# Kernel optimization log

Hardware: AMD Instinct MI355X
Metric: run time of the kernel (lower is better)

## Reference

```python
import jax
import jax.numpy as jnp
from jax import lax
import numpy as np

D_MODEL = 2048
BATCH = 32
SEQ = 256
DEPTH = 2
DEC_BATCH = 8
DEC_SEQ = 4096
PAST_LEN = 512

GRID_W = 64
HEAD_DIM = 64
A_HEADS = 12
A_KV_HEADS = 4
A_GROUP = A_HEADS // A_KV_HEADS
A_WIDTH = A_HEADS * HEAD_DIM
A_KV_WIDTH = A_KV_HEADS * HEAD_DIM
A_WINDOW = 128
A_BLOCK = 128
B_WIDTH = 512
HYENA_ORDER = 2
HYENA_BANDS = 16
HYENA_EMB = 1 + 2 * HYENA_BANDS
HYENA_HIDDEN = 64
SHORT_CONV = 3
C_HEADS = 12
C_WIDTH = C_HEADS * HEAD_DIM
NA_ROWS = 8
NA_COLS = 16
Q_BLOCK = 128
ROPE_BASE = 10000.0
EPS = 1e-6
NEG_INF = -1e30
N_BRANCH = 3
IN_SPLITS = (A_WIDTH, A_KV_WIDTH, A_KV_WIDTH, A_WIDTH, 3 * B_WIDTH, B_WIDTH, 3 * C_WIDTH, C_WIDTH, N_BRANCH * D_MODEL)
IN_WIDTH = sum(IN_SPLITS)
IN_OFFSETS = tuple(int(o) for o in np.cumsum(IN_SPLITS)[:-1])


F32 = jnp.float32


def rms_norm(x, w):
    xf = x.astype(F32)
    y = xf * lax.rsqrt(jnp.mean(xf * xf, axis=-1, keepdims=True) + EPS)
    return (y * w.astype(F32)).astype(x.dtype)


def axial_rope(L):
    t = jnp.arange(L)
    row = (t // GRID_W).astype(F32)
    col = (t % GRID_W).astype(F32)
    nf = HEAD_DIM // 4
    inv = jnp.power(ROPE_BASE, -jnp.arange(nf, dtype=F32) / nf)
    ang = jnp.concatenate([row[:, None] * inv[None], col[:, None] * inv[None]], axis=-1)
    return jnp.cos(ang), jnp.sin(ang)


def apply_rope(x, cos, sin):
    xf = x.astype(F32)
    half = HEAD_DIM // 2
    x1, x2 = xf[..., :half], xf[..., half:]
    c = cos[None, :, None, :]
    s = sin[None, :, None, :]
    return jnp.concatenate([x1 * c - x2 * s, x1 * s + x2 * c], axis=-1).astype(x.dtype)


def project(x, cond, p):
    mod = jnp.matmul(jax.nn.silu(cond), p["w_ada"]) + p["b_ada"]
    shift, scale, gate = jnp.split(mod, 3, axis=-1)
    h = rms_norm(x, p["norm_w"]) * (1 + scale) + shift
    u = jnp.matmul(h, p["w_in"])
    return jnp.split(u, list(IN_OFFSETS), axis=-1), gate


def context_attn(q, k, v, sink):
    Bn, S, Hk, G, dh = q.shape
    nb = S // Q_BLOCK
    scale = dh ** -0.5
    qb = jnp.moveaxis(q.reshape(Bn, nb, Q_BLOCK, Hk, G, dh), 1, 0)

    def block(qi):
        s = jnp.einsum('bqkgd,bskd->bkgqs', qi, k, preferred_element_type=F32) * scale
        if sink is not None:
            sk = jnp.broadcast_to(sink.astype(F32)[None, :, :, None, None], s.shape[:-1] + (1,))
            pr = jax.nn.softmax(jnp.concatenate([s, sk], axis=-1), axis=-1)[..., :S]
        else:
            pr = jax.nn.softmax(s, axis=-1)
        return jnp.einsum('bkgqs,bskd->bqkgd', pr.astype(v.dtype), v)

    o = lax.map(block, qb)
    return jnp.moveaxis(o, 0, 1).reshape(Bn, S, Hk * G * dh)


def window_attn_latent(q, k, v, ctx_k, ctx_v, sink):
    Bn, L, Hk, G, dh = q.shape
    P = ctx_k.shape[1]
    nb = L // A_BLOCK
    span = A_BLOCK + 2 * A_WINDOW
    scale = dh ** -0.5
    pad = ((0, 0), (A_WINDOW, A_WINDOW), (0, 0), (0, 0))
    kp = jnp.pad(k, pad)
    vp = jnp.pad(v, pad)
    qb = jnp.moveaxis(q.reshape(Bn, nb, A_BLOCK, Hk, G, dh), 1, 0)
    sink32 = sink.astype(F32)[None, :, :, None, None]

    def block(args):
        i, qi = args
        start = i * A_BLOCK
        kb = lax.dynamic_slice_in_dim(kp, start, span, axis=1)
        vb = lax.dynamic_slice_in_dim(vp, start, span, axis=1)
        qpos = start + jnp.arange(A_BLOCK)
        kpos = start - A_WINDOW + jnp.arange(span)
        valid = (jnp.abs(qpos[:, None] - kpos[None, :]) <= A_WINDOW) & (kpos >= 0)[None, :] & (kpos < L)[None, :]
        s_loc = jnp.einsum('bqkgd,bskd->bkgqs', qi, kb, preferred_element_type=F32) * scale
        s_loc = jnp.where(valid, s_loc, NEG_INF)
        s_ctx = jnp.einsum('bqkgd,bpkd->bkgqp', qi, ctx_k, preferred_element_type=F32) * scale
        sk = jnp.broadcast_to(sink32, s_loc.shape[:-1] + (1,))
        pr = jax.nn.softmax(jnp.concatenate([s_loc, s_ctx, sk], axis=-1), axis=-1).astype(v.dtype)
        return (jnp.einsum('bkgqs,bskd->bqkgd', pr[..., :span], vb)
                + jnp.einsum('bkgqp,bpkd->bqkgd', pr[..., span:span + P], ctx_v))

    o = lax.map(block, (jnp.arange(nb), qb))
    return jnp.moveaxis(o, 0, 1).reshape(Bn, L, Hk * G * dh)


def neighborhood_attn_latent(q, k, v, ctx_k, ctx_v, rpb):
    Bn, L, H, dh = q.shape
    rows = L // GRID_W
    kr = min(NA_ROWS, rows)
    n_nb = kr * NA_COLS
    scale = dh ** -0.5
    qg = jnp.moveaxis(q.reshape(Bn, rows, GRID_W, H, dh), 1, 0)
    kg = k.reshape(Bn, rows, GRID_W, H, dh)
    vg = v.reshape(Bn, rows, GRID_W, H, dh)
    col = jnp.arange(GRID_W)
    cstart = jnp.clip(col - NA_COLS // 2, 0, GRID_W - NA_COLS)
    col_idx = cstart[:, None] + jnp.arange(NA_COLS)[None, :]
    dcol = col_idx - col[:, None] + (NA_COLS - 1)
    rpb32 = rpb.astype(F32)

    def row_block(args):
        r, qr = args
        rstart = jnp.clip(r - NA_ROWS // 2, 0, rows - kr)
        kband = lax.dynamic_slice_in_dim(kg, rstart, kr, axis=1)
        vband = lax.dynamic_slice_in_dim(vg, rstart, kr, axis=1)
        kn = kband[:, :, col_idx]
        vn = vband[:, :, col_idx]
        drow = rstart + jnp.arange(kr) - r + (NA_ROWS - 1)
        bias = rpb32[:, drow[None, :, None], dcol[:, None, :]]
        s_nb = jnp.einsum('bwhd,brwjhd->bhwrj', qr, kn, preferred_element_type=F32) * scale + bias[None]
        s_nb = s_nb.reshape(Bn, H, GRID_W, n_nb)
        s_ctx = jnp.einsum('bwhd,bphd->bhwp', qr, ctx_k, preferred_element_type=F32) * scale
        pr = jax.nn.softmax(jnp.concatenate([s_nb, s_ctx], axis=-1), axis=-1).astype(v.dtype)
        p_nb = pr[..., :n_nb].reshape(Bn, H, GRID_W, kr, NA_COLS)
        return (jnp.einsum('bhwrj,brwjhd->bwhd', p_nb, vn)
                + jnp.einsum('bhwp,bphd->bwhd', pr[..., n_nb:], ctx_v))

    o = lax.map(row_block, (jnp.arange(rows), qg))
    return jnp.moveaxis(o, 0, 1).reshape(Bn, L, H * dh)


def hyena_spectrum(L, p):
    t = jnp.arange(L, dtype=F32) / L
    bands = 2.0 * jnp.pi * jnp.arange(1, HYENA_BANDS + 1, dtype=F32)
    ang = t[:, None] * bands[None, :]
    feats = jnp.concatenate([t[:, None], jnp.sin(ang), jnp.cos(ang)], axis=-1)
    freq = p["hy_freq"].astype(F32)
    z = jnp.sin(freq[0] * (feats @ p["hy_w1"].astype(F32) + p["hy_b1"].astype(F32)))
    z = jnp.sin(freq[1] * (z @ p["hy_w2"].astype(F32) + p["hy_b2"].astype(F32)))
    h = (z @ p["hy_w3"].astype(F32)).reshape(L, HYENA_ORDER, 2, B_WIDTH)
    h = h * jnp.exp(-jnp.abs(p["hy_decay"].astype(F32))[None] * t[:, None, None, None])
    fwd, bwd = h[:, :, 0], h[:, :, 1]
    two = jnp.concatenate([fwd, jnp.zeros((1, HYENA_ORDER, B_WIDTH), F32), bwd[:0:-1]], axis=0)
    return jnp.fft.rfft(two, axis=0)


def fft_conv(u, spec, skip):
    L = u.shape[1]
    uf = u.astype(F32)
    y = jnp.fft.irfft(jnp.fft.rfft(uf, n=2 * L, axis=1) * spec[None], n=2 * L, axis=1)[:, :L]
    return (y + uf * skip.astype(F32)).astype(u.dtype)


def short_conv(u, w, b):
    L = u.shape[1]
    half = SHORT_CONV // 2
    up = jnp.pad(u, ((0, 0), (half, SHORT_CONV - 1 - half), (0, 0)))
    y = b
    for j in range(SHORT_CONV):
        y = y + up[:, j:j + L] * w[j]
    return y


def hyena_mix(u, p):
    L = u.shape[1]
    spec = hyena_spectrum(L, p)
    u = short_conv(u, p["hy_conv_w"], p["hy_conv_b"])
    v, x1, x2 = jnp.split(u, 3, axis=-1)
    z = x1 * fft_conv(v, spec[:, 0], p["hy_skip"][0])
    return x2 * fft_conv(z, spec[:, 1], p["hy_skip"][1])


def merge_branches(ya, ag, yb, bg, yc, cg, mg, p):
    ga, gb, gc = jnp.split(mg, N_BRANCH, axis=-1)
    m = (jax.nn.sigmoid(ga) * jnp.matmul(ya * jax.nn.silu(ag), p["w_up_a"])
         + jax.nn.sigmoid(gb) * jnp.matmul(yb * jax.nn.silu(bg), p["w_up_b"])
         + jax.nn.sigmoid(gc) * jnp.matmul(yc * jax.nn.silu(cg), p["w_up_c"]))
    return jnp.matmul(m, p["w_out"])


def context_layer(x, cond, p):
    Bn, S, _ = x.shape
    (aq, ak, av, ag, bu, bg, cqkv, cg, mg), gate = project(x, cond, p)
    aq = aq.reshape(Bn, S, A_KV_HEADS, A_GROUP, HEAD_DIM)
    ak = ak.reshape(Bn, S, A_KV_HEADS, HEAD_DIM)
    av = av.reshape(Bn, S, A_KV_HEADS, HEAD_DIM)
    ya = context_attn(aq, ak, av, p["a_sink"].reshape(A_KV_HEADS, A_GROUP))
    yb = hyena_mix(bu, p)
    cq, ck, cv = jnp.split(cqkv, 3, axis=-1)
    cq = cq.reshape(Bn, S, C_HEADS, 1, HEAD_DIM)
    ck = ck.reshape(Bn, S, C_HEADS, HEAD_DIM)
    cv = cv.reshape(Bn, S, C_HEADS, HEAD_DIM)
    yc = context_attn(cq, ck, cv, None)
    out = merge_branches(ya, ag, yb, bg, yc, cg, mg, p)
    return x + gate * out, ak, av, ck, cv


def latent_layer(x, cond, ctx_ak, ctx_av, ctx_ck, ctx_cv, p):
    Bn, L, _ = x.shape
    (aq, ak, av, ag, bu, bg, cqkv, cg, mg), gate = project(x, cond, p)
    cos, sin = axial_rope(L)
    aq = apply_rope(aq.reshape(Bn, L, A_HEADS, HEAD_DIM), cos, sin).reshape(Bn, L, A_KV_HEADS, A_GROUP, HEAD_DIM)
    ak = apply_rope(ak.reshape(Bn, L, A_KV_HEADS, HEAD_DIM), cos, sin)
    av = av.reshape(Bn, L, A_KV_HEADS, HEAD_DIM)
    ya = window_attn_latent(aq, ak, av, ctx_ak, ctx_av, p["a_sink"].reshape(A_KV_HEADS, A_GROUP))
    yb = hyena_mix(bu, p)
    cq, ck, cv = jnp.split(cqkv, 3, axis=-1)
    cq = cq.reshape(Bn, L, C_HEADS, HEAD_DIM)
    ck = ck.reshape(Bn, L, C_HEADS, HEAD_DIM)
    cv = cv.reshape(Bn, L, C_HEADS, HEAD_DIM)
    yc = neighborhood_attn_latent(cq, ck, cv, ctx_ck, ctx_cv, p["c_rpb"])
    out = merge_branches(ya, ag, yb, bg, yc, cg, mg, p)
    return x + gate * out


def setup_inputs(seed: int = 0) -> dict:
    key = jax.random.key(seed)
    ks = jax.random.split(key, 32)

# ... rest of the reference not shown
```

## Files before the change

### kernel.hip

```cpp
#include <hip/hip_runtime.h>
#include <hip/hip_cooperative_groups.h>
#include <cstdio>
#include <cstdint>
namespace cg = cooperative_groups;

#define LAS __attribute__((address_space(3)))
typedef unsigned short bf16_t;
typedef short bf16x8 __attribute__((ext_vector_type(8)));
typedef float f32x4 __attribute__((ext_vector_type(4)));
typedef unsigned u32x4 __attribute__((ext_vector_type(4)));
typedef unsigned u32x2 __attribute__((ext_vector_type(2)));

constexpr int D = 2048, NCTXTOK = 8192, LLAT = 4096, LCTX = 256, PAST = 512;
constexpr int INW = 13312, U7W = 7168, MGW = 6144;
constexpr int NTHREADS = 512;
constexpr int LDS_BYTES = 131072;
constexpr size_t OUT_AK = 83886080ull, OUT_AV = 88080384ull, OUT_CK = 92274688ull, OUT_CV = 104857600ull;
constexpr size_t OFF_MOD = 4096;
constexpr size_t OFF_ROPE = OFF_MOD + 2ull * 9 * 6144 * 4;
constexpr size_t OFF_Z2 = OFF_ROPE + 8192;
constexpr size_t OFF_WTIN = OFF_Z2 + 2ull * 4352 * 64 * 4;
constexpr size_t OFF_WTUP = OFF_WTIN + 13312ull * 2048 * 2;
constexpr size_t OFF_WTOUT = OFF_WTUP + 2048ull * 2048 * 2;
constexpr size_t OFF_SPECL = OFF_WTOUT + 2048ull * 2048 * 2;
constexpr size_t OFF_SPECS = OFF_SPECL + 2ull * 512 * 8192 * 8;
constexpr size_t OFF_H = OFF_SPECS + 2ull * 512 * 512 * 8;
constexpr size_t OFF_U7 = OFF_H + 24576ull * 2048 * 2;
constexpr size_t OFF_MG = OFF_U7 + 24576ull * 7168 * 2;
constexpr size_t WS_END = OFF_MG + 24576ull * 6144 * 2;

struct Params { const float* in[29]; float* out; unsigned char* ws; };
enum { I_XP = 0, I_XS, I_C, I_CAK, I_CAV, I_CCK, I_CCV, I_CCTX, I_NW, I_WADA, I_BADA, I_WIN, I_SINK, I_HCW, I_HCB, I_HW1, I_HB1, I_HW2, I_HB2,
       I_HFREQ, I_HW3, I_HDEC, I_HSKIP, I_RPB, I_WUA, I_WUB, I_WUC, I_WOUT, I_FNW };

struct Chunk { int tok0, ntok, nctxb, lat_row0, latb0, nlatb; };
__device__ __forceinline__ Chunk get_chunk(int c) { Chunk k; if (c == 0) { k.tok0 = 0; k.ntok = 24576; k.nctxb = 32; k.lat_row0 = 8192; k.latb0 = 0; k.nlatb = 4; } else { k.tok0 = 24576; k.ntok = 16384; k.nctxb = 0; k.lat_row0 = 0; k.latb0 = 4; k.nlatb = 4; } return k; }
__device__ __forceinline__ int cond_of(int g) { return g < NCTXTOK ? 0 : 1 + ((g - NCTXTOK) >> 12); }

__device__ __forceinline__ unsigned cvt_pk_bf16(float lo, float hi) { unsigned r; asm volatile("v_cvt_pk_bf16_f32 %0, %1, %2" : "=v"(r) : "v"(lo), "v"(hi)); return r; }
__device__ __forceinline__ float bf_lo(unsigned u) { return __uint_as_float(u << 16); }
__device__ __forceinline__ float bf_hi(unsigned u) { return __uint_as_float(u & 0xffff0000u); }
__device__ __forceinline__ float bf2f(bf16_t b) { return __uint_as_float(((unsigned)b) << 16); }
__device__ __forceinline__ bf16_t f2bf(float f) { return (bf16_t)(cvt_pk_bf16(f, 0.f) & 0xffffu); }
__device__ __forceinline__ float wave_sum(float v) {
#pragma unroll
    for (int o = 1; o < 64; o <<= 1) v += __shfl_xor(v, o);
    return v;
}
__device__ __forceinline__ float sigmoidf_(float x) { return 1.f / (1.f + __expf(-x)); }

constexpr int BM = 256, BK = 64, HALF = 128, HTB = HALF * BK * 2;
__device__ __forceinline__ int lds_byte(int r, int c) { const int st = (r >> 4) * 2 + (c >> 5), rr = r & 15, cc = c & 31, ob = rr * 64 + cc * 2; return st * 1024 + (ob ^ (((ob >> 9) & 1) << 5)); }
__device__ __forceinline__ void stage_rc(int b, int& R, int& C) { const int st = b / 1024, sb = b % 1024, swz = sb ^ (((sb >> 9) & 1) << 5); R = (st >> 1) * 16 + swz / 64; C = (st & 1) * 32 + (swz % 64) / 2; }
__device__ __forceinline__ int perm32(int rho) { const int n = rho >> 4, i = rho & 15; return 8 * (i >> 2) + 4 * n + (i & 3); }

struct GSched { int nM, nN, ntile, G, c; };
template <int PER>
__device__ __forceinline__ bool gs_next(const GSched& S, int ui, int& pm, int& pn, int& br) {
    const int round = ui / PER; br = ui - round * PER;
    const long L = (long)round * S.G + S.c; if (L >= S.ntile) return false;
    int wgid = (int)L; { const int q = S.ntile / 8, r = S.ntile % 8, xcd = wgid % 8, off = wgid / 8; wgid = (xcd < r ? xcd * (q + 1) : r * (q + 1) + (xcd - r) * q) + off; }
    const int nig = 8 * S.nN, gid = wgid / nig, fm = gid * 8, gsz = (S.nM - fm) < 8 ? (S.nM - fm) : 8;
    pm = fm + ((wgid % nig) % gsz); pn = (wgid % nig) / gsz; return true;
}

template <int MODE>
__device__ __forceinline__ void gemm_phase(LAS unsigned char* lds, const Params& P, const int layer, const Chunk ck) {
    constexpr bool PERM = (MODE != 5);
    constexpr int PER = (MODE == 4) ? 3 : 1;
    int tid_ = threadIdx.x; asm volatile("" : "+v"(tid_));
    const int tid = tid_, wid = __builtin_amdgcn_readfirstlane(tid >> 6), lane = tid & 63, wr = wid >> 2, wc = wid & 3, fr = lane & 15, fq = lane >> 4;
    const char* Abase; const char* Bbase; unsigned lda, ldb; int nN;
// ... 74 lines not shown
                if (ck.tok0 + pm * BM < NCTXTOK) {
                    if (pn == 3) { kvo = P.out + OUT_AK; kvw = 256; kvc = colt - 768; }
                    else if (pn == 4) { kvo = P.out + OUT_AV; kvw = 256; kvc = colt - 1024; }
                    else if (pn >= 19 && pn < 22) { kvo = P.out + OUT_CK; kvw = 768; kvc = colt - 4864; }
                    else if (pn >= 22 && pn < 25) { kvo = P.out + OUT_CV; kvw = 768; kvc = colt - 5632; }
                }
#pragma unroll
                for (int ai = 0; ai < 2; ++ai)
#pragma unroll
                    for (int m = 0; m < 4; ++m) {
                        const int r = row0 + ai * HALF + m * 16;
#pragma unroll
                        for (int bj = 0; bj < 2; ++bj) {
                            const f32x4 v0 = acc[ai][bj][m][0], v1 = acc[ai][bj][m][1];
                            u32x4 w; w.x = cvt_pk_bf16(v0[0], v0[1]); w.y = cvt_pk_bf16(v0[2], v0[3]); w.z = cvt_pk_bf16(v1[0], v1[1]); w.w = cvt_pk_bf16(v1[2], v1[3]);
                            *(u32x4*)(dst + (size_t)r * ldd + bj * HALF) = w;
                            if (kvo) { const int g = ck.tok0 + r; const int bb = g >> 8, s = g & 255;
                                float* o = kvo + ((size_t)(bb * 2 + layer) * 256 + s) * kvw + kvc + bj * HALF;
                                *(f32x4*)o = v0; *(f32x4*)(o + 4) = v1; }
                        }
                    }
            } else if (MODE == 4) {
                const int colt = pn * BM + wc * 32 + 8 * fq;
                const bf16_t* mg = (const bf16_t*)(P.ws + OFF_MG);
                bf16_t* mo = (bf16_t*)(P.ws + OFF_H);
#pragma unroll
                for (int ai = 0; ai < 2; ++ai)
#pragma unroll
                    for (int m = 0; m < 4; ++m) {
                        const int r = row0 + ai * HALF + m * 16;
#pragma unroll
                        for (int bj = 0; bj < 2; ++bj) {
                            const int c0 = colt + bj * HALF;
                            const bf16_t* mr = mg + (size_t)r * MGW + c0;
                            float f[8];
                            if (br == 0) { const u32x4 ga = *(const u32x4*)mr, gb = *(const u32x4*)(mr + 2048);
#pragma unroll
                                for (int e = 0; e < 4; ++e) { f[2 * e] = (1.f + __expf(-bf_lo(gb[e]))) / (1.f + __expf(-bf_lo(ga[e]))); f[2 * e + 1] = (1.f + __expf(-bf_hi(gb[e]))) / (1.f + __expf(-bf_hi(ga[e]))); } }
                            else if (br == 1) { const u32x4 ga = *(const u32x4*)(mr + 2048), gb = *(const u32x4*)(mr + 4096);
#pragma unroll
                                for (int e = 0; e < 4; ++e) { f[2 * e] = (1.f + __expf(-bf_lo(gb[e]))) / (1.f + __expf(-bf_lo(ga[e]))); f[2 * e + 1] = (1.f + __expf(-bf_hi(gb[e]))) / (1.f + __expf(-bf_hi(ga[e]))); } }
                            else { const u32x4 ga = *(const u32x4*)(mr + 4096);
#pragma unroll
                                for (int e = 0; e < 4; ++e) { f[2 * e] = 1.f / (1.f + __expf(-bf_lo(ga[e]))); f[2 * e + 1] = 1.f / (1.f + __expf(-bf_hi(ga[e]))); } }
                            f32x4 v0 = acc[ai][bj][m][0], v1 = acc[ai][bj][m][1];
                            v0[0] *= f[0]; v0[1] *= f[1]; v0[2] *= f[2]; v0[3] *= f[3]; v1[0] *= f[4]; v1[1] *= f[5]; v1[2] *= f[6]; v1[3] *= f[7];
                            if (br == 2) { u32x4 w; w.x = cvt_pk_bf16(v0[0], v0[1]); w.y = cvt_pk_bf16(v0[2], v0[3]); w.z = cvt_pk_bf16(v1[0], v1[1]); w.w = cvt_pk_bf16(v1[2], v1[3]);
                                *(u32x4*)(mo + (size_t)r * D + c0) = w; v0 = (f32x4){0.f, 0.f, 0.f, 0.f}; v1 = v0; }
                            acc[ai][bj][m][0] = v0; acc[ai][bj][m][1] = v1;
                        }
                    }
            } else {
                const int colt = pn * BM + wc * 32 + 4 * fq;
#pragma unroll
                for (int ai = 0; ai < 2; ++ai)
#pragma unroll
                    for (int m = 0; m < 4; ++m) {
                        const int r = row0 + ai * HALF + m * 16; const int g = ck.tok0 + r;
                        const float* xo = (layer == 0) ? (g < NCTXTOK ? P.in[I_XP] + (size_t)g * D : P.in[I_XS] + (size_t)(g - NCTXTOK) * D) : P.out + (size_t)g * D;
                        float* yo = P.out + (size_t)g * D;
                        const float* gt = (const float*)(P.ws + OFF_MOD) + ((size_t)layer * 9 + cond_of(g)) * 6144 + 4096;
#pragma unroll
                        for (int bj = 0; bj < 2; ++bj)
#pragma unroll
                            for (int n = 0; n < 2; ++n) { const int c = colt + bj * HALF + n * 16;
                                const f32x4 xv = *(const f32x4*)(xo + c), gv = *(const f32x4*)(gt + c);
                                *(f32x4*)(yo + c) = xv + gv * acc[ai][bj][m][n]; }
                    }
            }
        }
        if (!has_next) break;
        if (MODE != 4) {
#pragma unroll
            for (int a = 0; a < 2; ++a)
#pragma unroll
                for (int b = 0; b < 2; ++b)
#pragma unroll
                    for (int m = 0; m < 4; ++m)
#pragma unroll
                        for (int n = 0; n < 2; ++n) acc[a][b][m][n] = (f32x4){0.f, 0.f, 0.f, 0.f};
        }
        pm = npm; pn = npn; br = nbr; cA = nA; cB = nB; nt = nnt; ++ui;
        if (wr == 1) PG8_BAR;
    }
    PG8_WAIT_V(0);
    PG8_BAR;
#undef PG8_SA
#undef PG8_SB
#undef PG8_STAGE
#undef PG8_LDA
// ... 127 lines not shown
        } else {
            const int j = it - 193, l = j / 68, tb = j % 68;
            const bool lng = tb < 64; const int t0 = lng ? tb * 64 : (tb - 64) * 64; const float invL = lng ? (1.f / 4096.f) : (1.f / 256.f);
            const int rowoff = l * 4352 + (lng ? 0 : 4096) + t0;
            float* feats = (float*)smem; float* z1 = feats + 64 * 33;
            for (int i = tid; i < 64 * 33; i += NTHREADS) { const int tl = i / 33, f = i % 33; const float t = (float)(t0 + tl) * invL;
                float v; if (f == 0) v = t; else if (f <= 16) v = sinpif(2.f * (float)f * t); else v = cospif(2.f * (float)(f - 16) * t); feats[i] = v; }
            __syncthreads();
            const int tl = tid >> 3, part = tid & 7;
            const float* w1 = P.in[I_HW1] + (size_t)l * 33 * 64; const float* b1 = P.in[I_HB1] + l * 64; const float* fr0 = P.in[I_HFREQ] + l * 128;
            for (int jj = 0; jj < 8; ++jj) { const int jo = part * 8 + jj; float a = b1[jo];
                for (int f = 0; f < 33; ++f) a += feats[tl * 33 + f] * w1[f * 64 + jo];
                z1[tl * 65 + jo] = sinf(fr0[jo] * a); }
            __syncthreads();
            const float* w2 = P.in[I_HW2] + (size_t)l * 64 * 64; const float* b2 = P.in[I_HB2] + l * 64; const float* fr1 = fr0 + 64;
            float* z2 = (float*)(P.ws + OFF_Z2);
            for (int jj = 0; jj < 8; ++jj) { const int jo = part * 8 + jj; float a = b2[jo];
                for (int f = 0; f < 64; ++f) a += z1[tl * 65 + f] * w2[f * 64 + jo];
                z2[(size_t)(rowoff + tl) * 64 + jo] = sinf(fr1[jo] * a); }
        }
    }
}

__device__ __forceinline__ void transpose_item(const float* W, int N, bf16_t* WT, int koff, int item, float* s, int tid) {
    const int nb = N / 128, kb = item / nb, nbk = item % nb, k0 = kb * 64, n0 = nbk * 128;
#pragma unroll
    for (int i = 0; i < 4; ++i) { const int kk = i * 16 + (tid >> 5), c4 = tid & 31; const f32x4 w = *(const f32x4*)(W + (size_t)(k0 + kk) * N + n0 + 4 * c4);
        float* d = s + kk * 129 + 4 * c4; d[0] = w[0]; d[1] = w[1]; d[2] = w[2]; d[3] = w[3]; }
    __syncthreads();
#pragma unroll
    for (int j = 0; j < 2; ++j) { const int n = (tid >> 3) + 64 * j, c8 = tid & 7; const float* q = s + (8 * c8) * 129 + n;
        u32x4 o; o.x = cvt_pk_bf16(q[0], q[129]); o.y = cvt_pk_bf16(q[2 * 129], q[3 * 129]); o.z = cvt_pk_bf16(q[4 * 129], q[5 * 129]); o.w = cvt_pk_bf16(q[6 * 129], q[7 * 129]);
        *(u32x4*)(WT + (size_t)(n0 + n) * 2048 + koff + k0 + 8 * c8) = o; }
    __syncthreads();
}

__device__ __forceinline__ void phase1(const Params& P, unsigned char* smem, const int layer, const int cidx, const Chunk ck) {
    int tid_ = threadIdx.x; asm volatile("" : "+v"(tid_));
    const int tid = tid_, lane = tid & 63, wave = tid >> 6;
    if (cidx == 0) {
        float2* data = (float2*)smem; float2* tw = (float2*)(smem + FFT_DATA_BYTES); float* w3s = (float*)(smem + FFT_DATA_BYTES + 32768);
        fft_init_tw(tw, tid);
        const float* z2 = (const float*)(P.ws + OFF_Z2) + (size_t)layer * 4352 * 64;
        const float* w3 = P.in[I_HW3] + (size_t)layer * 64 * 2048;
        const float* dec = P.in[I_HDEC] + layer * 2048;
        const float* skp = P.in[I_HSKIP] + layer * 1024;
        for (int it = blockIdx.x; it < 1024; it += gridDim.x) {
            const int o = it >> 9, c = it & 511;
            __syncthreads();
            if (tid < 128) { const int d = tid >> 6, j = tid & 63; w3s[tid] = w3[j * 2048 + o * 1024 + d * 512 + c]; }
            __syncthreads();
            const float df = fabsf(dec[o * 1024 + c]), db = fabsf(dec[o * 1024 + 512 + c]), sk = skp[o * 512 + c];
#pragma unroll 1
            for (int i = 0; i < 8; ++i) { const int t = tid + 512 * i; const f32x4* zr = (const f32x4*)(z2 + (size_t)t * 64);
                float af = 0.f, ab = 0.f;
#pragma unroll
                for (int j4 = 0; j4 < 16; ++j4) { const f32x4 z = zr[j4];
#pragma unroll
                    for (int e = 0; e < 4; ++e) { af += z[e] * w3s[j4 * 4 + e]; ab += z[e] * w3s[64 + j4 * 4 + e]; } }
                const float tt = (float)t * (1.f / 4096.f);
                af *= expf(-df * tt); ab *= expf(-db * tt);
                if (t == 0) { data[0] = make_float2(af + sk, 0.f); data[PHYS(4096)] = make_float2(0.f, 0.f); }
                else { data[PHYS(t)] = make_float2(af, 0.f); data[PHYS(8192 - t)] = make_float2(ab, 0.f); } }
            __syncthreads();
            fft_fwd_hi(data, tw, true, tid);
            fft_mid<false>(data, nullptr, (float2*)(P.ws + OFF_SPECL) + (size_t)(o * 512 + c) * 8192, 1.f / 8192.f, 0, tid);
        }
        for (int it = blockIdx.x; it < 64; it += gridDim.x) {
            const int o = it >> 5, c0 = (it & 31) * 16;
            __syncthreads();
            const int q = tid >> 5, ts = tid & 31, c = c0 + q;
            const float df = fabsf(dec[o * 1024 + c]), db = fabsf(dec[o * 1024 + 512 + c]), sk = skp[o * 512 + c];
#pragma unroll 1
            for (int i = 0; i < 8; ++i) { const int t = ts + 32 * i; const float* zr = z2 + (size_t)(4096 + t) * 64;
                float af = 0.f, ab = 0.f;
#pragma unroll 4
                for (int j = 0; j < 64; ++j) { const float z = zr[j]; af += z * w3[j * 2048 + o * 1024 + c]; ab += z * w3[j * 2048 + o * 1024 + 512 + c]; }
                const float tt = (float)t * (1.f / 256.f);
                af *= expf(-df * tt); ab *= expf(-db * tt);
                if (t == 0) { data[PHYS(q * 512)] = make_float2(af + sk, 0.f); data[PHYS(q * 512 + 256)] = make_float2(0.f, 0.f); }
                else { data[PHYS(q * 512 + t)] = make_float2(af, 0.f); data[PHYS(q * 512 + 512 - t)] = make_float2(ab, 0.f); } }
            __syncthreads();
            fft_fwd_hi(data, tw, false, tid);
            fft_mid<false>(data, nullptr, (float2*)(P.ws + OFF_SPECS) + (size_t)(o * 512 + c0) * 512, 1.f / 512.f, 0, tid);
        }
        __syncthreads();
        float* s = (float*)smem;
        for (int it = blockIdx.x; it < 4352; it += gridDim.x) {
            int r = it;
            if (r < 3328) { transpose_item(P.in[I_WIN] + (size_t)layer * 2048 * INW, INW, (bf16_t*)(P.ws + OFF_WTIN), 0, r, s, tid); continue; } r -= 3328;
            if (r < 512) { transpose_item(P.in[I_WOUT] + (size_t)layer * 2048 * 2048, 2048, (bf16_t*)(P.ws + OFF_WTOUT), 0, r, s, tid); continue; } r -= 512;
            if (r < 192) { transpose_item(P.in[I_WUA] + (size_t)layer * 768 * 2048, 2048, (bf16_t*)(P.ws + OFF_WTUP), 0, r, s, tid); continue; } r -= 192;
            if (r < 128) { transpose_item(P.in[I_WUB] + (size_t)layer * 512 * 2048, 2048, (bf16_t*)(P.ws + OFF_WTUP), 768, r, s, tid); continue; } r -= 128;
            transpose_item(P.in[I_WUC] + (size_t)layer * 768 * 2048, 2048, (bf16_t*)(P.ws + OFF_WTUP), 1280, r, s, tid);
        }
    }
    const float* nw = P.in[I_NW] + layer * D;
    for (int it = blockIdx.x; it < ck.ntok / 64; it += gridDim.x) {
#pragma unroll 1
        for (int i = 0; i < 8; ++i) {
            const int r = it * 64 + wave * 8 + i, g = ck.tok0 + r;
            const float* x = (layer == 0) ? (g < NCTXTOK ? P.in[I_XP] + (size_t)g * D : P.in[I_XS] + (size_t)(g - NCTXTOK) * D) : P.out + (size_t)g * D;
            const float* md = (const float*)(P.ws + OFF_MOD) + ((size_t)layer * 9 + cond_of(g)) * 6144;
            f32x4 v[8]; float ss = 0.f;
#pragma unroll
            for (int j = 0; j < 8; ++j) { v[j] = *(const f32x4*)(x + lane * 4 + 256 * j); ss += v[j][0] * v[j][0] + v[j][1] * v[j][1] + v[j][2] * v[j][2] + v[j][3] * v[j][3]; }
            const float rstd = rsqrtf(wave_sum(ss) * (1.f / D) + 1e-6f);
            bf16_t* h = (bf16_t*)(P.ws + OFF_H) + (size_t)r * D;
#pragma unroll
            for (int j = 0; j < 8; ++j) { const int k = lane * 4 + 256 * j; const f32x4 w = *(const f32x4*)(nw + k), sh = *(const f32x4*)(md + k), sc = *(const f32x4*)(md + 2048 + k);
                f32x4 y;
#pragma unroll
                for (int e = 0; e < 4; ++e) y[e] = v[j][e] * rstd * w[e] * (1.f + sc[e]) + sh[e];
                u32x2 o; o.x = cvt_pk_bf16(y[0], y[1]); o.y = cvt_pk_bf16(y[2], y[3]); *(u32x2*)(h + k) = o; }
        }
    }
}

__device__ __forceinline__ void hy_transpose_item(const Params& P, float* s, const int layer, const Chunk ck, int item, int tid) {
    const int tb = item >> 3, cb = item & 7, t0 = tb * 64;
    const int ctxrows = ck.nctxb * 256;
    const int Ls = (t0 < ctxrows) ? 256 : 4096; const int tin = (t0 < ctxrows) ? (t0 & 255) : ((t0 - ck.lat_row0) & 4095);
    const bool first = (tin == 0), lastb = (tin + 64 == Ls);
    const bf16_t* U = (const bf16_t*)(P.ws + OFF_U7);
    for (int idx = tid; idx < 66 * 32; idx += NTHREADS) { const int rr = idx >> 5, ch = idx & 31;
        const bool valid = !((rr == 0 && first) || (rr == 65 && lastb));
        u32x4 w = (u32x4){0u, 0u, 0u, 0u};
        if (valid) w = *(const u32x4*)(U + (size_t)(t0 - 1 + rr) * U7W + 2048 + cb * 256 + ch * 8);
        float* d = s + rr * 257 + ch * 8; d[0] = bf_lo(w.x); d[1] = bf_hi(w.x); d[2] = bf_lo(w.y); d[3] = bf_hi(w.y); d[4] = bf_lo(w.z); d[5] = bf_hi(w.z); d[6] = bf_lo(w.w); d[7] = bf_hi(w.w); }
    __syncthreads();
    const int tch = tid & 7;
#pragma unroll
    for (int j = 0; j < 4; ++j) {
        const int col = (tid >> 3) + 64 * j, cc = cb * 256 + col;
        float o[8];
        if (cb < 6) { const float* cw = P.in[I_HCW] + (size_t)layer * 3 * 1536; const float w0 = cw[cc], w1 = cw[1536 + cc], w2 = cw[3072 + cc], bb = P.in[I_HCB][layer * 1536 + cc];
#pragma unroll
// ... 148 lines not shown
            ATT_COMMIT(ti);
            __syncthreads();
            if (ti + 1 < ntiles) ATT_ISSUE(ti + 1);
            const bf16_t* Ks = KV + (ti & 1) * (2 * 64 * 72);
#pragma unroll
            for (int g = 0; g < NG; ++g) attn_tile<1>(S[g], Ks, Ks + 64 * 72, qf[g], rpbs, qrow[g], lt0 + (ti - nct) * 64, fr, fq);
        }
    } else {
        for (; ti < ntiles; ++ti) {
            ATT_COMMIT(ti);
            __syncthreads();
            if (ti + 1 < ntiles) ATT_ISSUE(ti + 1);
            const bf16_t* Ks = KV + (ti & 1) * (2 * 64 * 72);
#pragma unroll
            for (int g = 0; g < NG; ++g) attn_tile<2>(S[g], Ks, Ks + 64 * 72, qf[g], rpbs, qrow[g], lt0 + (ti - nct) * 64, fr, fq);
        }
    }
#undef ATT_ISSUE
#undef ATT_COMMIT
#pragma unroll
    for (int g = 0; g < NG; ++g) {
        float lsum = S[g].lsum;
        lsum += __shfl_xor(lsum, 16); lsum += __shfl_xor(lsum, 32);
        const float inv = 1.f / lsum;
        const int gcol = isA ? 1280 + hd[g] * 64 : 6400 + hd[g] * 64;
        bf16_t* gp = U + (size_t)(seq_row0 + qrow[g]) * U7W + gcol + fq * 4;
#pragma unroll
        for (int dt = 0; dt < 4; ++dt) { const u32x2 gw = *(const u32x2*)(gp + dt * 16);
            const float g0 = bf_lo(gw.x), g1 = bf_hi(gw.x), g2 = bf_lo(gw.y), g3 = bf_hi(gw.y);
            u32x2 ow; ow.x = cvt_pk_bf16(S[g].o[dt][0] * inv * g0 * sigmoidf_(g0), S[g].o[dt][1] * inv * g1 * sigmoidf_(g1)); ow.y = cvt_pk_bf16(S[g].o[dt][2] * inv * g2 * sigmoidf_(g2), S[g].o[dt][3] * inv * g3 * sigmoidf_(g3));
            *(u32x2*)(gp + dt * 16) = ow; }
    }
}

__device__ __forceinline__ void phase3a(const Params& P, unsigned char* smem, const int layer, const Chunk ck) {
    int tid_ = threadIdx.x; asm volatile("" : "+v"(tid_));
    const int tid = tid_;
    const int n_latC = ck.nlatb * 12 * 16, n_latA = ck.nlatb * 4 * 32, n_ctxC = ck.nctxb * 12, n_ctxA = ck.nctxb * 4 * 2;
    const int n_attn = n_latC + n_latA + n_ctxC + n_ctxA;
    const int n_tr = (ck.ntok / 64) * 8;
    for (int it = blockIdx.x; it < n_attn + n_tr; it += gridDim.x) {
        if (it < n_attn) {
            int r = it;
            if (r < n_latC) { const int b = ck.latb0 + r / 192; r %= 192; attn_item<2>(P, smem, layer, ck, 1, b, r >> 4, r & 15); }
            else if ((r -= n_latC) < n_latA) { const int b = ck.latb0 + r / 128; r %= 128; attn_item<3>(P, smem, layer, ck, 0, b, r >> 5, r & 31); }
            else if ((r -= n_latA) < n_ctxC) { attn_item<2>(P, smem, layer, ck, 3, r / 12, r % 12, 0); }
            else { r -= n_ctxC; attn_item<3>(P, smem, layer, ck, 2, r >> 3, (r >> 1) & 3, r & 1); }
// ... 67 lines not shown
__device__ __forceinline__ void phase_final(const Params& P) {
    int tid_ = threadIdx.x; asm volatile("" : "+v"(tid_));
    const int tid = tid_, lane = tid & 63, wave = tid >> 6;
    const float* fw = P.in[I_FNW];
    for (int it = blockIdx.x; it < 40960 / 8; it += gridDim.x) {
        const int g = it * 8 + wave; float* x = P.out + (size_t)g * D;
        f32x4 v[8]; float ss = 0.f;
#pragma unroll
        for (int j = 0; j < 8; ++j) { v[j] = *(const f32x4*)(x + lane * 4 + 256 * j); ss += v[j][0] * v[j][0] + v[j][1] * v[j][1] + v[j][2] * v[j][2] + v[j][3] * v[j][3]; }
        const float rstd = rsqrtf(wave_sum(ss) * (1.f / D) + 1e-6f);
#pragma unroll
        for (int j = 0; j < 8; ++j) { const int k = lane * 4 + 256 * j; const f32x4 w = *(const f32x4*)(fw + k); *(f32x4*)(x + k) = v[j] * rstd * w; }
    }
}

__global__ void __launch_bounds__(NTHREADS, 2) fwd_megakernel(Params P) {
    extern __shared__ __attribute__((aligned(16))) unsigned char smem[];
    cg::grid_group grid = cg::this_grid();
#ifndef PMASK
#define PMASK 0xff
#endif
    if (PMASK & 1) phase0(P, smem);
    grid.sync();
    for (int layer = 0; layer < 2; ++layer) {
        for (int c = 0; c < 2; ++c) {
            const Chunk ck = get_chunk(c);
            if (PMASK & 2) phase1(P, smem, layer, c, ck);
            grid.sync();
            if (PMASK & 4) gemm_phase<2>((LAS unsigned char*)smem, P, layer, ck);
            grid.sync();
            if (PMASK & 8) phase3a(P, smem, layer, ck);
            grid.sync();
            if (PMASK & 16) phase3b(P, smem, layer, ck);
            grid.sync();
            if (PMASK & 32) gemm_phase<4>((LAS unsigned char*)smem, P, layer, ck);
            grid.sync();
            if (PMASK & 64) gemm_phase<5>((LAS unsigned char*)smem, P, layer, ck);
            grid.sync();
        }
    }
    if (PMASK & 128) phase_final(P);
}

extern "C" void kernel_launch(void* const* d_in, const int* in_sizes, int n_in, void* d_out, int out_size, void* d_ws, size_t ws_size, hipStream_t stream) {
    static int grid_blocks = 0;
    if (grid_blocks == 0) {
// ... 19 lines not shown
```

Measured before the change: 9.562 ms.

## Precompute Hyena filters in new phase, per-wave transposes, batched epilogue loads, rcp sigmoid

Moves the Hyena implicit-filter projection (z2·w3 with decay and skip) out of the per-layer FFT loop into a new phase0b. It computes all filters for both layers once, with w3 staged in shared memory and 64 accumulators per thread, and writes them to new workspace buffers that the FFT stage then just loads. The weight transpose now runs one small 64x32 tile per wave with no block barriers. The gate and residual GEMM epilogues batch their global loads ahead of use and hoist the per-tile gate vector, and RMSNorm handles two rows per iteration with the norm and modulation coefficients hoisted. Divisions in sigmoid and softmax normalisation become hardware reciprocals. This adds a grid sync and more workspace, changes precision slightly, and raises register pressure in phase0b.

```diff
diff --git a/kernel.hip b/kernel.hip
--- a/kernel.hip
+++ b/kernel.hip
@@ -27,7 +27,9 @@
 constexpr size_t OFF_H = OFF_SPECS + 2ull * 512 * 512 * 8;
 constexpr size_t OFF_U7 = OFF_H + 24576ull * 2048 * 2;
 constexpr size_t OFF_MG = OFF_U7 + 24576ull * 7168 * 2;
-constexpr size_t WS_END = OFF_MG + 24576ull * 6144 * 2;
+constexpr size_t OFF_HFL = OFF_MG + 24576ull * 6144 * 2;
+constexpr size_t OFF_HFS = OFF_HFL + 2ull * 2 * 512 * 2 * 4096 * 4;
+constexpr size_t WS_END = OFF_HFS + 2ull * 2 * 512 * 2 * 256 * 4;
 
 struct Params { const float* in[29]; float* out; unsigned char* ws; };
 enum { I_XP = 0, I_XS, I_C, I_CAK, I_CAV, I_CCK, I_CCV, I_CCTX, I_NW, I_WADA, I_BADA, I_WIN, I_SINK, I_HCW, I_HCB, I_HW1, I_HB1, I_HW2, I_HB2,
@@ -47,7 +49,7 @@
     for (int o = 1; o < 64; o <<= 1) v += __shfl_xor(v, o);
     return v;
 }
-__device__ __forceinline__ float sigmoidf_(float x) { return 1.f / (1.f + __expf(-x)); }
+__device__ __forceinline__ float sigmoidf_(float x) { return __builtin_amdgcn_rcpf(1.f + __expf(-x)); }
 
 constexpr int BM = 256, BK = 64, HALF = 128, HTB = HALF * BK * 2;
 __device__ __forceinline__ int lds_byte(int r, int c) { const int st = (r >> 4) * 2 + (c >> 5), rr = r & 15, cc = c & 31, ob = rr * 64 + cc * 2; return st * 1024 + (ob ^ (((ob >> 9) & 1) << 5)); }
@@ -168,27 +170,31 @@
                     }
             } else if (MODE == 4) {
                 const int colt = pn * BM + wc * 32 + 8 * fq;
-                const bf16_t* mg = (const bf16_t*)(P.ws + OFF_MG);
+                const bf16_t* mg = (const bf16_t*)(P.ws + OFF_MG) + (br == 0 ? 0 : (br == 1 ? 2048 : 4096));
                 bf16_t* mo = (bf16_t*)(P.ws + OFF_H);
 #pragma unroll
                 for (int ai = 0; ai < 2; ++ai)
 #pragma unroll
-                    for (int m = 0; m < 4; ++m) {
+                  for (int mh = 0; mh < 2; ++mh) {
+                    u32x4 ga[2][2], gb[2][2];
+#pragma unroll
+                    for (int ml = 0; ml < 2; ++ml)
+#pragma unroll
+                        for (int bj = 0; bj < 2; ++bj) { const bf16_t* mr = mg + (size_t)(row0 + ai * HALF + (mh * 2 + ml) * 16) * MGW + colt + bj * HALF;
+                            ga[ml][bj] = *(const u32x4*)mr; if (br != 2) gb[ml][bj] = *(const u32x4*)(mr + 2048); }
+#pragma unroll
+                    for (int ml = 0; ml < 2; ++ml) {
+                        const int m = mh * 2 + ml;
                         const int r = row0 + ai * HALF + m * 16;
 #pragma unroll
                         for (int bj = 0; bj < 2; ++bj) {
                             const int c0 = colt + bj * HALF;
-                            const bf16_t* mr = mg + (size_t)r * MGW + c0;
                             float f[8];
-                            if (br == 0) { const u32x4 ga = *(const u32x4*)mr, gb = *(const u32x4*)(mr + 2048);
-#pragma unroll
-                                for (int e = 0; e < 4; ++e) { f[2 * e] = (1.f + __expf(-bf_lo(gb[e]))) / (1.f + __expf(-bf_lo(ga[e]))); f[2 * e + 1] = (1.f + __expf(-bf_hi(gb[e]))) / (1.f + __expf(-bf_hi(ga[e]))); } }
-                            else if (br == 1) { const u32x4 ga = *(const u32x4*)(mr + 2048), gb = *(const u32x4*)(mr + 4096);
-#pragma unroll
-                                for (int e = 0; e < 4; ++e) { f[2 * e] = (1.f + __expf(-bf_lo(gb[e]))) / (1.f + __expf(-bf_lo(ga[e]))); f[2 * e + 1] = (1.f + __expf(-bf_hi(gb[e]))) / (1.f + __expf(-bf_hi(ga[e]))); } }
-                            else { const u32x4 ga = *(const u32x4*)(mr + 4096);
-#pragma unroll
-                                for (int e = 0; e < 4; ++e) { f[2 * e] = 1.f / (1.f + __expf(-bf_lo(ga[e]))); f[2 * e + 1] = 1.f / (1.f + __expf(-bf_hi(ga[e]))); } }
+#pragma unroll
+                            for (int e = 0; e < 4; ++e) {
+                                const float d0 = __builtin_amdgcn_rcpf(1.f + __expf(-bf_lo(ga[ml][bj][e]))), d1 = __builtin_amdgcn_rcpf(1.f + __expf(-bf_hi(ga[ml][bj][e])));
+                                if (br != 2) { f[2 * e] = (1.f + __expf(-bf_lo(gb[ml][bj][e]))) * d0; f[2 * e + 1] = (1.f + __expf(-bf_hi(gb[ml][bj][e]))) * d1; }
+                                else { f[2 * e] = d0; f[2 * e + 1] = d1; } }
                             f32x4 v0 = acc[ai][bj][m][0], v1 = acc[ai][bj][m][1];
                             v0[0] *= f[0]; v0[1] *= f[1]; v0[2] *= f[2]; v0[3] *= f[3]; v1[0] *= f[4]; v1[1] *= f[5]; v1[2] *= f[6]; v1[3] *= f[7];
                             if (br == 2) { u32x4 w; w.x = cvt_pk_bf16(v0[0], v0[1]); w.y = cvt_pk_bf16(v0[2], v0[3]); w.z = cvt_pk_bf16(v1[0], v1[1]); w.w = cvt_pk_bf16(v1[2], v1[3]);
@@ -196,22 +202,34 @@
                             acc[ai][bj][m][0] = v0; acc[ai][bj][m][1] = v1;
                         }
                     }
+                  }
             } else {
                 const int colt = pn * BM + wc * 32 + 4 * fq;
+                const int g0 = ck.tok0 + pm * BM;
+                const float* gt = (const float*)(P.ws + OFF_MOD) + ((size_t)layer * 9 + cond_of(g0)) * 6144 + 4096 + colt;
+                f32x4 gv[2][2];
+#pragma unroll
+                for (int bj = 0; bj < 2; ++bj)
+#pragma unroll
+                    for (int n = 0; n < 2; ++n) gv[bj][n] = *(const f32x4*)(gt + bj * HALF + n * 16);
 #pragma unroll
                 for (int ai = 0; ai < 2; ++ai)
 #pragma unroll
-                    for (int m = 0; m < 4; ++m) {
-                        const int r = row0 + ai * HALF + m * 16; const int g = ck.tok0 + r;
-                        const float* xo = (layer == 0) ? (g < NCTXTOK ? P.in[I_XP] + (size_t)g * D : P.in[I_XS] + (size_t)(g - NCTXTOK) * D) : P.out + (size_t)g * D;
-                        float* yo = P.out + (size_t)g * D;
-                        const float* gt = (const float*)(P.ws + OFF_MOD) + ((size_t)layer * 9 + cond_of(g)) * 6144 + 4096;
-#pragma unroll
-                        for (int bj = 0; bj < 2; ++bj)
-#pragma unroll
-                            for (int n = 0; n < 2; ++n) { const int c = colt + bj * HALF + n * 16;
-                                const f32x4 xv = *(const f32x4*)(xo + c), gv = *(const f32x4*)(gt + c);
-                                *(f32x4*)(yo + c) = xv + gv * acc[ai][bj][m][n]; }
+                    for (int mh = 0; mh < 2; ++mh) {
+                        f32x4 xv[2][2][2];
+#pragma unroll
+                        for (int ml = 0; ml < 2; ++ml) { const int g = ck.tok0 + row0 + ai * HALF + (mh * 2 + ml) * 16;
+                            const float* xo = (layer == 0) ? (g < NCTXTOK ? P.in[I_XP] + (size_t)g * D : P.in[I_XS] + (size_t)(g - NCTXTOK) * D) : P.out + (size_t)g * D;
+#pragma unroll
+                            for (int bj = 0; bj < 2; ++bj)
+#pragma unroll
+                                for (int n = 0; n < 2; ++n) xv[ml][bj][n] = *(const f32x4*)(xo + colt + bj * HALF + n * 16); }
+#pragma unroll
+                        for (int ml = 0; ml < 2; ++ml) { const int m = mh * 2 + ml; const int g = ck.tok0 + row0 + ai * HALF + m * 16; float* yo = P.out + (size_t)g * D + colt;
+#pragma unroll
+                            for (int bj = 0; bj < 2; ++bj)
+#pragma unroll
+                                for (int n = 0; n < 2; ++n) *(f32x4*)(yo + bj * HALF + n * 16) = xv[ml][bj][n] + gv[bj][n] * acc[ai][bj][m][n]; }
                     }
             }
         }
@@ -385,46 +403,75 @@
     }
 }
 
-__device__ __forceinline__ void transpose_item(const float* W, int N, bf16_t* WT, int koff, int item, float* s, int tid) {
-    const int nb = N / 128, kb = item / nb, nbk = item % nb, k0 = kb * 64, n0 = nbk * 128;
-#pragma unroll
-    for (int i = 0; i < 4; ++i) { const int kk = i * 16 + (tid >> 5), c4 = tid & 31; const f32x4 w = *(const f32x4*)(W + (size_t)(k0 + kk) * N + n0 + 4 * c4);
-        float* d = s + kk * 129 + 4 * c4; d[0] = w[0]; d[1] = w[1]; d[2] = w[2]; d[3] = w[3]; }
-    __syncthreads();
-#pragma unroll
-    for (int j = 0; j < 2; ++j) { const int n = (tid >> 3) + 64 * j, c8 = tid & 7; const float* q = s + (8 * c8) * 129 + n;
-        u32x4 o; o.x = cvt_pk_bf16(q[0], q[129]); o.y = cvt_pk_bf16(q[2 * 129], q[3 * 129]); o.z = cvt_pk_bf16(q[4 * 129], q[5 * 129]); o.w = cvt_pk_bf16(q[6 * 129], q[7 * 129]);
-        *(u32x4*)(WT + (size_t)(n0 + n) * 2048 + koff + k0 + 8 * c8) = o; }
-    __syncthreads();
+
+__device__ __forceinline__ void phase0b(const Params& P, unsigned char* smem) {
+    int tid_ = threadIdx.x; asm volatile("" : "+v"(tid_));
+    const int tid = tid_;
+    float* w3s = (float*)smem;
+    for (int it = blockIdx.x; it < 2 * 2 * 16 * 9; it += gridDim.x) {
+        const int tb = it % 9, cg = (it / 9) & 15, o = (it / 144) & 1, l = it / 288;
+        const bool lng = tb < 8;
+        __syncthreads();
+        const float* w3 = P.in[I_HW3] + (size_t)l * 64 * 2048;
+        for (int i = tid; i < 4096; i += NTHREADS) { const int j = i >> 6, cc = i & 63; w3s[i] = w3[j * 2048 + o * 1024 + (cc >> 5) * 512 + cg * 32 + (cc & 31)]; }
+        __syncthreads();
+        if (lng || tid < 256) {
+            const int t = lng ? tb * 512 + tid : tid;
+            const float tt = lng ? (float)t * (1.f / 4096.f) : (float)t * (1.f / 256.f);
+            const f32x4* zr = (const f32x4*)((const float*)(P.ws + OFF_Z2) + ((size_t)l * 4352 + (lng ? t : 4096 + t)) * 64);
+            float acc[64];
+#pragma unroll
+            for (int cc = 0; cc < 64; ++cc) acc[cc] = 0.f;
+#pragma unroll 1
+            for (int j4 = 0; j4 < 16; ++j4) { const f32x4 z = zr[j4];
+#pragma unroll
+                for (int e = 0; e < 4; ++e) { const f32x4* wr = (const f32x4*)(w3s + (j4 * 4 + e) * 64);
+#pragma unroll
+                    for (int c4 = 0; c4 < 16; ++c4) { const f32x4 w = wr[c4]; acc[4 * c4] += z[e] * w[0]; acc[4 * c4 + 1] += z[e] * w[1]; acc[4 * c4 + 2] += z[e] * w[2]; acc[4 * c4 + 3] += z[e] * w[3]; } } }
+            const float* dec = P.in[I_HDEC] + l * 2048 + o * 1024;
+            const float* skp = P.in[I_HSKIP] + l * 1024 + o * 512;
+#pragma unroll
+            for (int cc = 0; cc < 64; ++cc) { const int d = cc >> 5, c = cg * 32 + (cc & 31);
+                float v = acc[cc] * expf(-fabsf(dec[d * 512 + c]) * tt);
+                if (d == 0 && t == 0) v += skp[c];
+                const size_t fi = (((size_t)(l * 2 + o) * 512 + c) * 2 + d);
+                if (lng) ((float*)(P.ws + OFF_HFL))[fi * 4096 + t] = v; else ((float*)(P.ws + OFF_HFS))[fi * 256 + t] = v; }
+        }
+    }
+}
+
+__device__ __forceinline__ void transpose_item(const float* W, int N, bf16_t* WT, int koff, int item, float* scr, int lane) {
+    const int nblk = N / 32, kb = item / nblk, nb = item % nblk, k0 = 64 * kb, n0 = 32 * nb;
+    float v[32];
+#pragma unroll
+    for (int i = 0; i < 32; ++i) { const int kk = 2 * i + (lane >> 5); v[i] = W[(size_t)(k0 + kk) * N + n0 + (lane & 31)]; }
+#pragma unroll
+    for (int i = 0; i < 32; ++i) { const int kk = 2 * i + (lane >> 5); scr[kk * 33 + (lane & 31)] = v[i]; }
+    asm volatile("s_waitcnt lgkmcnt(0)" ::: "memory");
+    const int c = lane & 7;
+#pragma unroll
+    for (int j = 0; j < 4; ++j) { const int n = (lane >> 3) + 8 * j; const float* q = scr + (8 * c) * 33 + n;
+        u32x4 o; o.x = cvt_pk_bf16(q[0], q[33]); o.y = cvt_pk_bf16(q[2 * 33], q[3 * 33]); o.z = cvt_pk_bf16(q[4 * 33], q[5 * 33]); o.w = cvt_pk_bf16(q[6 * 33], q[7 * 33]);
+        *(u32x4*)(WT + (size_t)(n0 + n) * 2048 + koff + k0 + 8 * c) = o; }
+    asm volatile("s_waitcnt lgkmcnt(0)" ::: "memory");
 }
 
 __device__ __forceinline__ void phase1(const Params& P, unsigned char* smem, const int layer, const int cidx, const Chunk ck) {
     int tid_ = threadIdx.x; asm volatile("" : "+v"(tid_));
     const int tid = tid_, lane = tid & 63, wave = tid >> 6;
     if (cidx == 0) {
-        float2* data = (float2*)smem; float2* tw = (float2*)(smem + FFT_DATA_BYTES); float* w3s = (float*)(smem + FFT_DATA_BYTES + 32768);
+        float2* data = (float2*)smem; float2* tw = (float2*)(smem + FFT_DATA_BYTES);
         fft_init_tw(tw, tid);
-        const float* z2 = (const float*)(P.ws + OFF_Z2) + (size_t)layer * 4352 * 64;
-        const float* w3 = P.in[I_HW3] + (size_t)layer * 64 * 2048;
-        const float* dec = P.in[I_HDEC] + layer * 2048;
-        const float* skp = P.in[I_HSKIP] + layer * 1024;
         for (int it = blockIdx.x; it < 1024; it += gridDim.x) {
             const int o = it >> 9, c = it & 511;
             __syncthreads();
-            if (tid < 128) { const int d = tid >> 6, j = tid & 63; w3s[tid] = w3[j * 2048 + o * 1024 + d * 512 + c]; }
-            __syncthreads();
-            const float df = fabsf(dec[o * 1024 + c]), db = fabsf(dec[o * 1024 + 512 + c]), sk = skp[o * 512 + c];
-#pragma unroll 1
-            for (int i = 0; i < 8; ++i) { const int t = tid + 512 * i; const f32x4* zr = (const f32x4*)(z2 + (size_t)t * 64);
-                float af = 0.f, ab = 0.f;
-#pragma unroll
-                for (int j4 = 0; j4 < 16; ++j4) { const f32x4 z = zr[j4];
-#pragma unroll
-                    for (int e = 0; e < 4; ++e) { af += z[e] * w3s[j4 * 4 + e]; ab += z[e] * w3s[64 + j4 * 4 + e]; } }
-                const float tt = (float)t * (1.f / 4096.f);
-                af *= expf(-df * tt); ab *= expf(-db * tt);
-                if (t == 0) { data[0] = make_float2(af + sk, 0.f); data[PHYS(4096)] = make_float2(0.f, 0.f); }
-                else { data[PHYS(t)] = make_float2(af, 0.f); data[PHYS(8192 - t)] = make_float2(ab, 0.f); } }
+            const float* hf = (const float*)(P.ws + OFF_HFL) + ((size_t)(layer * 2 + o) * 512 + c) * 2 * 4096;
+            const int t0 = tid * 8;
+            const f32x4 f0 = *(const f32x4*)(hf + t0), f1 = *(const f32x4*)(hf + t0 + 4), b0 = *(const f32x4*)(hf + 4096 + t0), b1 = *(const f32x4*)(hf + 4096 + t0 + 4);
+#pragma unroll
+            for (int e = 0; e < 8; ++e) { const int t = t0 + e; const float fv = e < 4 ? f0[e] : f1[e - 4], bv = e < 4 ? b0[e] : b1[e - 4];
+                data[PHYS(t)] = make_float2(fv, 0.f);
+                if (t == 0) data[PHYS(4096)] = make_float2(0.f, 0.f); else data[PHYS(8192 - t)] = make_float2(bv, 0.f); }
             __syncthreads();
             fft_fwd_hi(data, tw, true, tid);
             fft_mid<false>(data, nullptr, (float2*)(P.ws + OFF_SPECL) + (size_t)(o * 512 + c) * 8192, 1.f / 8192.f, 0, tid);
@@ -432,50 +479,52 @@
         for (int it = blockIdx.x; it < 64; it += gridDim.x) {
             const int o = it >> 5, c0 = (it & 31) * 16;
             __syncthreads();
-            const int q = tid >> 5, ts = tid & 31, c = c0 + q;
-            const float df = fabsf(dec[o * 1024 + c]), db = fabsf(dec[o * 1024 + 512 + c]), sk = skp[o * 512 + c];
-#pragma unroll 1
-            for (int i = 0; i < 8; ++i) { const int t = ts + 32 * i; const float* zr = z2 + (size_t)(4096 + t) * 64;
-                float af = 0.f, ab = 0.f;
-#pragma unroll 4
-                for (int j = 0; j < 64; ++j) { const float z = zr[j]; af += z * w3[j * 2048 + o * 1024 + c]; ab += z * w3[j * 2048 + o * 1024 + 512 + c]; }
-                const float tt = (float)t * (1.f / 256.f);
-                af *= expf(-df * tt); ab *= expf(-db * tt);
-                if (t == 0) { data[PHYS(q * 512)] = make_float2(af + sk, 0.f); data[PHYS(q * 512 + 256)] = make_float2(0.f, 0.f); }
-                else { data[PHYS(q * 512 + t)] = make_float2(af, 0.f); data[PHYS(q * 512 + 512 - t)] = make_float2(ab, 0.f); } }
+            const int q = tid >> 5, t0 = (tid & 31) * 8, c = c0 + q;
+            const float* hf = (const float*)(P.ws + OFF_HFS) + ((size_t)(layer * 2 + o) * 512 + c) * 2 * 256;
+            const f32x4 f0 = *(const f32x4*)(hf + t0), f1 = *(const f32x4*)(hf + t0 + 4), b0 = *(const f32x4*)(hf + 256 + t0), b1 = *(const f32x4*)(hf + 256 + t0 + 4);
+#pragma unroll
+            for (int e = 0; e < 8; ++e) { const int t = t0 + e; const float fv = e < 4 ? f0[e] : f1[e - 4], bv = e < 4 ? b0[e] : b1[e - 4];
+                data[PHYS(q * 512 + t)] = make_float2(fv, 0.f);
+                if (t == 0) data[PHYS(q * 512 + 256)] = make_float2(0.f, 0.f); else data[PHYS(q * 512 + 512 - t)] = make_float2(bv, 0.f); }
             __syncthreads();
             fft_fwd_hi(data, tw, false, tid);
             fft_mid<false>(data, nullptr, (float2*)(P.ws + OFF_SPECS) + (size_t)(o * 512 + c0) * 512, 1.f / 512.f, 0, tid);
         }
         __syncthreads();
-        float* s = (float*)smem;
-        for (int it = blockIdx.x; it < 4352; it += gridDim.x) {
+        float* scr = (float*)smem + wave * (64 * 33);
+        const int gw = blockIdx.x * 8 + wave, NGW = gridDim.x * 8;
+        for (int it = gw; it < 17408; it += NGW) {
             int r = it;
-            if (r < 3328) { transpose_item(P.in[I_WIN] + (size_t)layer * 2048 * INW, INW, (bf16_t*)(P.ws + OFF_WTIN), 0, r, s, tid); continue; } r -= 3328;
-            if (r < 512) { transpose_item(P.in[I_WOUT] + (size_t)layer * 2048 * 2048, 2048, (bf16_t*)(P.ws + OFF_WTOUT), 0, r, s, tid); continue; } r -= 512;
-            if (r < 192) { transpose_item(P.in[I_WUA] + (size_t)layer * 768 * 2048, 2048, (bf16_t*)(P.ws + OFF_WTUP), 0, r, s, tid); continue; } r -= 192;
-            if (r < 128) { transpose_item(P.in[I_WUB] + (size_t)layer * 512 * 2048, 2048, (bf16_t*)(P.ws + OFF_WTUP), 768, r, s, tid); continue; } r -= 128;
-            transpose_item(P.in[I_WUC] + (size_t)layer * 768 * 2048, 2048, (bf16_t*)(P.ws + OFF_WTUP), 1280, r, s, tid);
+            if (r < 13312) { transpose_item(P.in[I_WIN] + (size_t)layer * 2048 * INW, INW, (bf16_t*)(P.ws + OFF_WTIN), 0, r, scr, lane); continue; } r -= 13312;
+            if (r < 2048) { transpose_item(P.in[I_WOUT] + (size_t)layer * 2048 * 2048, 2048, (bf16_t*)(P.ws + OFF_WTOUT), 0, r, scr, lane); continue; } r -= 2048;
+            if (r < 768) { transpose_item(P.in[I_WUA] + (size_t)layer * 768 * 2048, 2048, (bf16_t*)(P.ws + OFF_WTUP), 0, r, scr, lane); continue; } r -= 768;
+            if (r < 512) { transpose_item(P.in[I_WUB] + (size_t)layer * 512 * 2048, 2048, (bf16_t*)(P.ws + OFF_WTUP), 768, r, scr, lane); continue; } r -= 512;
+            transpose_item(P.in[I_WUC] + (size_t)layer * 768 * 2048, 2048, (bf16_t*)(P.ws + OFF_WTUP), 1280, r, scr, lane);
         }
     }
     const float* nw = P.in[I_NW] + layer * D;
     for (int it = blockIdx.x; it < ck.ntok / 64; it += gridDim.x) {
+        const int g0 = ck.tok0 + it * 64;
+        const float* md = (const float*)(P.ws + OFF_MOD) + ((size_t)layer * 9 + cond_of(g0)) * 6144;
+        f32x4 ma[8], mb[8];
+#pragma unroll
+        for (int j = 0; j < 8; ++j) { const int k = lane * 4 + 256 * j; const f32x4 w = *(const f32x4*)(nw + k), sc = *(const f32x4*)(md + 2048 + k); mb[j] = *(const f32x4*)(md + k); ma[j] = w * (1.f + sc); }
 #pragma unroll 1
-        for (int i = 0; i < 8; ++i) {
-            const int r = it * 64 + wave * 8 + i, g = ck.tok0 + r;
+        for (int i = 0; i < 4; ++i) {
+            const int r = it * 64 + wave * 8 + 2 * i, g = ck.tok0 + r;
             const float* x = (layer == 0) ? (g < NCTXTOK ? P.in[I_XP] + (size_t)g * D : P.in[I_XS] + (size_t)(g - NCTXTOK) * D) : P.out + (size_t)g * D;
-            const float* md = (const float*)(P.ws + OFF_MOD) + ((size_t)layer * 9 + cond_of(g)) * 6144;
-            f32x4 v[8]; float ss = 0.f;
-#pragma unroll
-            for (int j = 0; j < 8; ++j) { v[j] = *(const f32x4*)(x + lane * 4 + 256 * j); ss += v[j][0] * v[j][0] + v[j][1] * v[j][1] + v[j][2] * v[j][2] + v[j][3] * v[j][3]; }
-            const float rstd = rsqrtf(wave_sum(ss) * (1.f / D) + 1e-6f);
+            f32x4 v0[8], v1[8]; float s0 = 0.f, s1 = 0.f;
+#pragma unroll
+            for (int j = 0; j < 8; ++j) { v0[j] = *(const f32x4*)(x + lane * 4 + 256 * j); v1[j] = *(const f32x4*)(x + D + lane * 4 + 256 * j); }
+#pragma unroll
+            for (int j = 0; j < 8; ++j) { s0 += v0[j][0] * v0[j][0] + v0[j][1] * v0[j][1] + v0[j][2] * v0[j][2] + v0[j][3] * v0[j][3]; s1 += v1[j][0] * v1[j][0] + v1[j][1] * v1[j][1] + v1[j][2] * v1[j][2] + v1[j][3] * v1[j][3]; }
+            const float r0 = rsqrtf(wave_sum(s0) * (1.f / D) + 1e-6f), r1 = rsqrtf(wave_sum(s1) * (1.f / D) + 1e-6f);
             bf16_t* h = (bf16_t*)(P.ws + OFF_H) + (size_t)r * D;
 #pragma unroll
-            for (int j = 0; j < 8; ++j) { const int k = lane * 4 + 256 * j; const f32x4 w = *(const f32x4*)(nw + k), sh = *(const f32x4*)(md + k), sc = *(const f32x4*)(md + 2048 + k);
-                f32x4 y;
-#pragma unroll
-                for (int e = 0; e < 4; ++e) y[e] = v[j][e] * rstd * w[e] * (1.f + sc[e]) + sh[e];
-                u32x2 o; o.x = cvt_pk_bf16(y[0], y[1]); o.y = cvt_pk_bf16(y[2], y[3]); *(u32x2*)(h + k) = o; }
+            for (int j = 0; j < 8; ++j) { const int k = lane * 4 + 256 * j;
+                const f32x4 y0 = v0[j] * r0 * ma[j] + mb[j], y1 = v1[j] * r1 * ma[j] + mb[j];
+                u32x2 o0, o1; o0.x = cvt_pk_bf16(y0[0], y0[1]); o0.y = cvt_pk_bf16(y0[2], y0[3]); o1.x = cvt_pk_bf16(y1[0], y1[1]); o1.y = cvt_pk_bf16(y1[2], y1[3]);
+                *(u32x2*)(h + k) = o0; *(u32x2*)(h + D + k) = o1; }
         }
     }
 }
@@ -670,7 +719,7 @@
     for (int g = 0; g < NG; ++g) {
         float lsum = S[g].lsum;
         lsum += __shfl_xor(lsum, 16); lsum += __shfl_xor(lsum, 32);
-        const float inv = 1.f / lsum;
+        const float inv = __builtin_amdgcn_rcpf(lsum);
         const int gcol = isA ? 1280 + hd[g] * 64 : 6400 + hd[g] * 64;
         bf16_t* gp = U + (size_t)(seq_row0 + qrow[g]) * U7W + gcol + fq * 4;
 #pragma unroll
@@ -784,6 +833,8 @@
 #endif
     if (PMASK & 1) phase0(P, smem);
     grid.sync();
+    if (PMASK & 1) phase0b(P, smem);
+    grid.sync();
     for (int layer = 0; layer < 2; ++layer) {
         for (int c = 0; c < 2; ++c) {
             const Chunk ck = get_chunk(c);
```

After: 8.954 ms. 1.07x faster.
